# Optimization experiments

Measured on AMD Instinct MI355X. Metric: run time of the kernel, lower is better.

## Reference

```python
"""Hybrid decoder block (Griffin-style gated parallel merge of two token mixers).

Per layer:
  h = h + W_mix_out( sigmoid(g_attn) * Y_attn + sigmoid(g_conv) * Y_conv )
      where u = RMSNorm(h), a single combined projection u @ W_in yields
      [q | k | v | conv_z | conv_B | conv_C | g_attn | g_conv];
      Y_attn = W_attn_proj( sliding-window GQA with rotary and per-head sinks )
      Y_conv = W_conv_proj( B * causal_depthwise_conv3( C * z ) )
  h = h + CrossAttn(RMSNorm(h), RMSNorm(mem))         (4 heads, 256 memory tokens)
  h = h + SwiGLU(RMSNorm(h))
final: RMSNorm(h)

Inputs:  x (BATCH, SEQ, D_MODEL), mem (BATCH, 256, D_MODEL), per-layer weights
         stacked on a leading DEPTH axis.
Output:  (BATCH, SEQ, D_MODEL)
"""
import jax, jax.numpy as jnp
from jax import lax
import numpy as np

D_MODEL = 2048
BATCH = 4
SEQ = 4096
DEPTH = 1

MEM_TOKENS = 256
HEAD_DIM = 64
N_Q_HEADS = 16
N_KV_HEADS = 4
Q_PER_KV = N_Q_HEADS // N_KV_HEADS
ATTN_WIDTH = N_Q_HEADS * HEAD_DIM
KV_WIDTH = N_KV_HEADS * HEAD_DIM
WINDOW = 128
BLOCK = 128
ROPE_THETA = 10000.0
CONV_WIDTH = 1024
CONV_K = 3
X_HEADS = 4
X_HEAD_DIM = 128
X_WIDTH = X_HEADS * X_HEAD_DIM
FFN_HIDDEN = -(-(8 * D_MODEL) // (3 * 256)) * 256
EPS = 1e-6
IN_SIZES = (ATTN_WIDTH, KV_WIDTH, KV_WIDTH, CONV_WIDTH, CONV_WIDTH, CONV_WIDTH, D_MODEL, D_MODEL)
IN_WIDTH = ATTN_WIDTH + 2 * KV_WIDTH + 3 * CONV_WIDTH + 2 * D_MODEL


def rms_norm(x, g):
    xf = x.astype(jnp.float32)
    y = xf * lax.rsqrt(jnp.mean(xf * xf, axis=-1, keepdims=True) + EPS)
    return (y * g.astype(jnp.float32)).astype(x.dtype)


def rope(x, positions):
    half = HEAD_DIM // 2
    inv_freq = ROPE_THETA ** (-jnp.arange(half, dtype=jnp.float32) / half)
    ang = positions.astype(jnp.float32)[:, None] * inv_freq[None, :]
    cos = jnp.cos(ang)[None, :, None, :]
    sin = jnp.sin(ang)[None, :, None, :]
    xf = x.astype(jnp.float32)
    x1, x2 = xf[..., :half], xf[..., half:]
    out = jnp.concatenate([x1 * cos - x2 * sin, x2 * cos + x1 * sin], axis=-1)
    return out.astype(x.dtype)


def _with_prev_block(t):
    pad = [(0, 0)] * t.ndim
    pad[1] = (1, 0)
    prev = jnp.pad(t, pad)[:, :-1]
    return jnp.concatenate([prev, t], axis=2)


def sliding_window_attention(q, k, v, sinks):
    b, t = q.shape[0], q.shape[1]
    nb = t // BLOCK
    qb = q.reshape(b, nb, BLOCK, N_KV_HEADS, Q_PER_KV, HEAD_DIM)
    kband = _with_prev_block(k.reshape(b, nb, BLOCK, N_KV_HEADS, HEAD_DIM))
    vband = _with_prev_block(v.reshape(b, nb, BLOCK, N_KV_HEADS, HEAD_DIM))
    scale = HEAD_DIM ** -0.5
    s = jnp.einsum('bnqhgd,bnkhd->bnhgqk', qb, kband).astype(jnp.float32) * scale
    blk = jnp.arange(nb)[:, None]
    q_pos = blk * BLOCK + jnp.arange(BLOCK)[None, :]
    k_pos = (blk - 1) * BLOCK + jnp.arange(2 * BLOCK)[None, :]
    diff = q_pos[:, :, None] - k_pos[:, None, :]
    valid = (diff >= 0) & (diff < WINDOW) & (k_pos[:, None, :] >= 0)
    s = jnp.where(valid[None, :, None, None, :, :], s, -jnp.inf)
    sink = sinks.astype(jnp.float32).reshape(N_KV_HEADS, Q_PER_KV)[None, None, :, :, None, None]
    m = jnp.maximum(jnp.max(s, axis=-1, keepdims=True), sink)
    p = jnp.exp(s - m)
    p = p / (jnp.sum(p, axis=-1, keepdims=True) + jnp.exp(sink - m))
    o = jnp.einsum('bnhgqk,bnkhd->bnqhgd', p.astype(v.dtype), vband)
    return o.reshape(b, t, ATTN_WIDTH)


def short_gated_conv(z, gate_b, gate_c, conv_w):
    t = z.shape[1]
    cz = gate_c * z
    zp = jnp.pad(cz, ((0, 0), (CONV_K - 1, 0), (0, 0)))
    y = conv_w[0] * zp[:, 0:t]
    for j in range(1, CONV_K):
        y = y + conv_w[j] * zp[:, j:j + t]
    return gate_b * y


def cross_attention(u, mem_n, w_xq, w_xkv, w_xo):
    b, t = u.shape[0], u.shape[1]
    q = (u @ w_xq).reshape(b, t, X_HEADS, X_HEAD_DIM)
    kv = mem_n @ w_xkv
    k = kv[..., :X_WIDTH].reshape(b, -1, X_HEADS, X_HEAD_DIM)
    v = kv[..., X_WIDTH:].reshape(b, -1, X_HEADS, X_HEAD_DIM)
    s = jnp.einsum('bthd,bmhd->bhtm', q, k).astype(jnp.float32) * (X_HEAD_DIM ** -0.5)
    p = jax.nn.softmax(s, axis=-1)
    o = jnp.einsum('bhtm,bmhd->bthd', p.astype(v.dtype), v).reshape(b, t, X_WIDTH)
    return o @ w_xo


def setup_inputs(seed: int = 0) -> dict:
    key = jax.random.key(seed)
    ks = jax.random.split(key, 20)
    f32 = jnp.float32

    def w(k, shape, fan_in):
        return jax.random.normal(k, shape, f32) * (fan_in ** -0.5)

    def gain(k, shape):
        return 1.0 + 0.01 * jax.random.normal(k, shape, f32)

    return {
        "x": jax.random.normal(ks[0], (BATCH, SEQ, D_MODEL), f32),
        "mem": jax.random.normal(ks[1], (BATCH, MEM_TOKENS, D_MODEL), f32),
        "g_mix": gain(ks[2], (DEPTH, D_MODEL)),
        "w_in": w(ks[3], (DEPTH, D_MODEL, IN_WIDTH), D_MODEL),
        "conv_w": w(ks[4], (DEPTH, CONV_K, CONV_WIDTH), CONV_K),
        "attn_sinks": 0.5 * jax.random.normal(ks[5], (DEPTH, N_Q_HEADS), f32),
        "w_attn_proj": w(ks[6], (DEPTH, ATTN_WIDTH, D_MODEL), ATTN_WIDTH),
        "w_conv_proj": w(ks[7], (DEPTH, CONV_WIDTH, D_MODEL), CONV_WIDTH),
        "w_mix_out": w(ks[8], (DEPTH, D_MODEL, D_MODEL), D_MODEL),
        "g_xattn": gain(ks[9], (DEPTH, D_MODEL)),
        "g_mem": gain(ks[10], (DEPTH, D_MODEL)),
        "w_xq": w(ks[11], (DEPTH, D_MODEL, X_WIDTH), D_MODEL),
        "w_xkv": w(ks[12], (DEPTH, D_MODEL, 2 * X_WIDTH), D_MODEL),
        "w_xo": w(ks[13], (DEPTH, X_WIDTH, D_MODEL), X_WIDTH),
        "g_ffn": gain(ks[14], (DEPTH, D_MODEL)),
        "w_ffn_in": w(ks[15], (DEPTH, D_MODEL, 2 * FFN_HIDDEN), D_MODEL),
        "w_ffn_out": w(ks[16], (DEPTH, FFN_HIDDEN, D_MODEL), FFN_HIDDEN),
        "g_final": gain(ks[17], (D_MODEL,)),
    }


def reference(x, mem, g_mix, w_in, conv_w, attn_sinks, w_attn_proj, w_conv_proj, w_mix_out,
              g_xattn, g_mem, w_xq, w_xkv, w_xo, g_ffn, w_ffn_in, w_ffn_out, g_final):
    b, t = x.shape[0], x.shape[1]
    positions = jnp.arange(t, dtype=jnp.int32)
    split_points = np.cumsum(IN_SIZES)[:-1].tolist()
    h = x
    for l in range(DEPTH):
        u = rms_norm(h, g_mix[l])
        proj = u @ w_in[l]
        q, k, v, z, gb, gc, gate_a, gate_c = jnp.split(proj, split_points, axis=-1)
        q = rope(q.reshape(b, t, N_Q_HEADS, HEAD_DIM), positions)
        k = rope(k.reshape(b, t, N_KV_HEADS, HEAD_DIM), positions)
        v = v.reshape(b, t, N_KV_HEADS, HEAD_DIM)
        y_attn = sliding_window_attention(q, k, v, attn_sinks[l]) @ w_attn_proj[l]
        y_conv = short_gated_conv(z, gb, gc, conv_w[l]) @ w_conv_proj[l]
        merged = jax.nn.sigmoid(gate_a) * y_attn + jax.nn.sigmoid(gate_c) * y_conv
        h = h + merged @ w_mix_out[l]
        u = rms_norm(h, g_xattn[l])
        mem_n = rms_norm(mem, g_mem[l])
        h = h + cross_attention(u, mem_n, w_xq[l], w_xkv[l], w_xo[l])
        u = rms_norm(h, g_ffn[l])
        hid = u @ w_ffn_in[l]
        h = h + (jax.nn.silu(hid[..., :FFN_HIDDEN]) * hid[..., FFN_HIDDEN:]) @ w_ffn_out[l]
    return rms_norm(h, g_final)
```

## Files before the change

kernel.hip:

```cpp
#include <hip/hip_runtime.h>
#include <hip/hip_cooperative_groups.h>
#include <cstdio>
#include <cstdint>
namespace cg = cooperative_groups;
#ifndef USE_CG_FIRST
#define USE_CG_FIRST 1
#endif
namespace pg8 {
#define PG8_LAS __attribute__((address_space(3)))
typedef unsigned short bf16_t;
typedef short bf16x8 __attribute__((ext_vector_type(8)));
typedef float f32x4 __attribute__((ext_vector_type(4)));
typedef unsigned u32x4 __attribute__((ext_vector_type(4)));
constexpr int BM = 256, BK = 64, HALF = 128, HTB = HALF * BK * 2  , STAGE_BYTES = 8 * HTB, NXCD = 8, WGM = 8;

__host__ __device__ __forceinline__ int lds_byte(int r, int c) { const int st = (r >> 4) * 2 + (c >> 5), rr = r & 15, cc = c & 31, ob = rr * 64 + cc * 2; return st * 1024 + (ob ^ (((ob >> 9) & 1) << 5)); }
__host__ __device__ __forceinline__ void stage_rc(int b, int& R, int& C) { const int st = b / 1024, sb = b % 1024, swz = sb ^ (((sb >> 9) & 1) << 5); R = (st >> 1) * 16 + swz / 64; C = (st & 1) * 32 + (swz % 64) / 2; }
__host__ __device__ __forceinline__ int perm32(int rho) { const int n = rho >> 4, i = rho & 15; return 8 * (i >> 2) + 4 * n + (i & 3); }

struct Unit { int pm, pn; };
struct Gemm { const bf16_t* A; const bf16_t* Bt; int M, N, K; };

struct StaticOrder {
    int nM, nN, nwg, G, c;
    __host__ __device__ void init(int M, int N, int G_, int c_) { nM = M / BM; nN = N / BM; nwg = nM * nN; G = G_; c = c_; }
    __host__ __device__ bool next(int i, Unit& u) const {
        const long L = (long)i * G + c; if (L >= nwg) return false;
        int wgid = (int)L; { const int q = nwg / NXCD, r = nwg % NXCD, xcd = wgid % NXCD, off = wgid / NXCD; wgid = (xcd < r ? xcd * (q + 1) : r * (q + 1) + (xcd - r) * q) + off; }
        const int nig = WGM * nN, gid = wgid / nig, fm = gid * WGM, gsz = (nM - fm) < WGM ? (nM - fm) : WGM;
        u.pm = fm + ((wgid % nig) % gsz); u.pn = (wgid % nig) / gsz; return true;
    }
    __device__ __forceinline__ void a_ready(const Unit&) const {}
    __device__ __forceinline__ void done(const Unit&) const {}
};

__device__ __forceinline__ unsigned cvt_pk_bf16(float lo, float hi) { unsigned r; asm volatile("v_cvt_pk_bf16_f32 %0, %1, %2" : "=v"(r) : "v"(lo), "v"(hi)); return r; }
typedef float f32x2 __attribute__((ext_vector_type(2)));
template <class Epi, class Sched, bool ALIGN_EPI = false, bool SP2 = false>
__device__ __forceinline__ void gemm_phase(PG8_LAS unsigned char* lds, const Gemm g, const Sched& S, const Epi& E) {
    const int tid = threadIdx.x, wid = __builtin_amdgcn_readfirstlane(tid >> 6), lane = tid & 63, wr = wid >> 2, wc = wid & 3, fr = lane & 15, fq = lane >> 4;
    const int K = g.K, nt = K / BK;
    unsigned voffA[2], voffB[2];
#pragma unroll
    for (int i = 0; i < 2; ++i) { int R, C; stage_rc(tid * 16 + i * 8192, R, C); const int Rb = Epi::PERM ? ((R & ~31) + perm32(R & 31)) : R;
        voffA[i] = (unsigned)(R * K + C) * 2u; voffB[i] = (unsigned)(Rb * K + C) * 2u; }
    const size_t kstep = (size_t)(BK * 2);
    const size_t hstep = (size_t)HALF * K * 2;
    const size_t tstep = 2 * hstep;
    const unsigned ldsw = (unsigned)wid * 1024u;
    const int aoff = lds_byte(wr * 64 + fr, fq * 8), boff = lds_byte(wc * 32 + fr, fq * 8);
#define PG8_SA(b, h) (((b) * 2 + (h)) * HTB)
#define PG8_SB(b, h) ((4 + (b) * 2 + (h)) * HTB)
#define PG8_STAGE(bufoff, gbase, voff) do { _Pragma("unroll") for (int _i = 0; _i < 2; ++_i) \
        __builtin_amdgcn_global_load_lds((const unsigned*)((const char*)(gbase) + (voff)[_i]), (PG8_LAS unsigned*)(lds + (bufoff) + ldsw + _i * 8192), 16, 0, 0); } while (0)
#define PG8_LDA(dst, b, h) do { _Pragma("unroll") for (int m = 0; m < 4; ++m) _Pragma("unroll") for (int k = 0; k < 2; ++k) dst[m][k] = *(const PG8_LAS bf16x8*)(lds + PG8_SA(b, h) + aoff + m * 2048 + k * 1024); } while (0)
#define PG8_LDB(dst, b, h) do { _Pragma("unroll") for (int n = 0; n < 2; ++n) _Pragma("unroll") for (int k = 0; k < 2; ++k) dst[n][k] = *(const PG8_LAS bf16x8*)(lds + PG8_SB(b, h) + boff + n * 2048 + k * 1024); } while (0)
#define PG8_MMA(ai, bj, At, Bt) do { __builtin_amdgcn_s_setprio(1); _Pragma("unroll") for (int m = 0; m < 4; ++m) _Pragma("unroll") for (int n = 0; n < 2; ++n) _Pragma("unroll") for (int k = 0; k < 2; ++k) \
        acc[ai][bj][m][n] = __builtin_amdgcn_mfma_f32_16x16x32_bf16(Bt[n][k], At[m][k], acc[ai][bj][m][n], 0, 0, 0); __builtin_amdgcn_s_setprio(0); } while (0)
#define PG8_WAIT_V(n) asm volatile("s_waitcnt vmcnt(" #n ")" ::: "memory")
#define PG8_WAIT_L(n) asm volatile("s_waitcnt lgkmcnt(" #n ")" ::: "memory")
#define PG8_BAR __builtin_amdgcn_s_barrier()
#define PG8_SCHED __builtin_amdgcn_sched_barrier(0)
    Unit cur, nxt; int ui = 0;
    if (!S.next(0, cur)) return;
    f32x4 acc[2][2][4][2];
#pragma unroll
    for (int a = 0; a < 2; ++a)
#pragma unroll
        for (int b = 0; b < 2; ++b)
#pragma unroll
            for (int m = 0; m < 4; ++m)
#pragma unroll
                for (int n = 0; n < 2; ++n) acc[a][b][m][n] = (f32x4){0.f, 0.f, 0.f, 0.f};
    bf16x8 At[4][2], B0[2][2], B1[2][2];
    const char* cA = (const char*)g.A + (size_t)cur.pm * tstep; const char* cB = (const char*)g.Bt + (size_t)cur.pn * tstep;
    S.a_ready(cur);
    if constexpr (SP2) {
        PG8_STAGE(PG8_SB(0, 0), cB, voffB); PG8_STAGE(PG8_SB(0, 1), cB + hstep, voffB); PG8_STAGE(PG8_SA(0, 0), cA, voffA); PG8_STAGE(PG8_SA(0, 1), cA + hstep, voffA);
        if (wr == 1) PG8_BAR;
        PG8_WAIT_V(2); PG8_BAR;
        PG8_STAGE(PG8_SB(1, 0), cB + kstep, voffB); PG8_STAGE(PG8_SA(1, 0), cA + kstep, voffA); PG8_STAGE(PG8_SB(1, 1), cB + hstep + kstep, voffB);
        PG8_WAIT_V(6); PG8_BAR;
    } else {
        PG8_STAGE(PG8_SB(0, 0), cB, voffB); PG8_STAGE(PG8_SA(0, 0), cA, voffA); PG8_STAGE(PG8_SB(0, 1), cB + hstep, voffB); PG8_STAGE(PG8_SA(0, 1), cA + hstep, voffA);
        if (wr == 1) PG8_BAR;
        PG8_WAIT_V(4); PG8_BAR;
        PG8_STAGE(PG8_SB(1, 0), cB + kstep, voffB); PG8_STAGE(PG8_SA(1, 0), cA + kstep, voffA); PG8_STAGE(PG8_SB(1, 1), cB + hstep + kstep, voffB);
        PG8_WAIT_V(6); PG8_BAR;
    }
// ... 131 lines not shown
        for (int ai = 0; ai < 2; ++ai)
#pragma unroll
            for (int m = 0; m < 4; ++m) { const int row = row0 + ai * HALF + m * 16; const float r = (ss ? rstd_of(ss, row) : 1.0f) * scale;
#pragma unroll
                for (int bj = 0; bj < 2; ++bj) *(u32x4*)(O + (size_t)row * ldc + col0 + bj * HALF) = pack8(acc[ai][bj][m][0] * r, acc[ai][bj][m][1] * r); }
    }
};
struct EpiFfn {
    static constexpr bool PERM = true, AFTER_DRAIN = false;
    bf16_t* O; const float* ss;
    __device__ __forceinline__ void operator()(const f32x4 (&acc)[2][2][4][2], const Unit& u, int wr, int wc, int fr, int fq) const {
        const int row0 = u.pm * BM + wr * 64 + fr, col0 = u.pn * HALF + wc * 32 + 8 * fq;
#pragma unroll
        for (int ai = 0; ai < 2; ++ai)
#pragma unroll
            for (int m = 0; m < 4; ++m) { const int row = row0 + ai * HALF + m * 16; const float r = rstd_of(ss, row);
                const f32x4 g0 = acc[ai][0][m][0] * r, g1 = acc[ai][0][m][1] * r, u0 = acc[ai][1][m][0] * r, u1 = acc[ai][1][m][1] * r;
                *(u32x4*)(O + (size_t)row * 5632 + col0) = pack8(g0 * sigmoid4(g0) * u0, g1 * sigmoid4(g1) * u1); }
    }
};
struct EpiT1 {
    static constexpr bool PERM = true, AFTER_DRAIN = false;
    float* T1; const bf16_t* sa;
    __device__ __forceinline__ void operator()(const f32x4 (&acc)[2][2][4][2], const Unit& u, int wr, int wc, int fr, int fq) const {
        const int row0 = u.pm * BM + wr * 64 + fr, col0 = u.pn * BM + wc * 32 + 8 * fq;
#pragma unroll
        for (int ai = 0; ai < 2; ++ai) {
            u32x4 g[4][2];
#pragma unroll
            for (int m = 0; m < 4; ++m)
#pragma unroll
                for (int bj = 0; bj < 2; ++bj) g[m][bj] = *(const u32x4*)(sa + (size_t)(row0 + ai * HALF + m * 16) * 2048 + col0 + bj * HALF);
#pragma unroll
            for (int m = 0; m < 4; ++m) { const size_t off = (size_t)(row0 + ai * HALF + m * 16) * 2048 + col0;
#pragma unroll
                for (int bj = 0; bj < 2; ++bj) { f32x4 g0, g1; unpack8(g[m][bj], g0, g1);
                    *(f32x4*)(T1 + off + bj * HALF) = g0 * acc[ai][bj][m][0]; *(f32x4*)(T1 + off + bj * HALF + 4) = g1 * acc[ai][bj][m][1]; } }
        }
    }
};
struct EpiMerged {
    static constexpr bool PERM = true, AFTER_DRAIN = false;
    const float* T1; const bf16_t* sc; bf16_t* O;
    __device__ __forceinline__ void operator()(const f32x4 (&acc)[2][2][4][2], const Unit& u, int wr, int wc, int fr, int fq) const {
        const int row0 = u.pm * BM + wr * 64 + fr, col0 = u.pn * BM + wc * 32 + 8 * fq;
#pragma unroll
        for (int ai = 0; ai < 2; ++ai)
#pragma unroll
            for (int mh = 0; mh < 2; ++mh) {
                u32x4 g[2][2]; f32x4 t[2][2][2];
#pragma unroll
                for (int mm = 0; mm < 2; ++mm)
#pragma unroll
                    for (int bj = 0; bj < 2; ++bj) { const size_t off = (size_t)(row0 + ai * HALF + (2 * mh + mm) * 16) * 2048 + col0 + bj * HALF;
                        g[mm][bj] = *(const u32x4*)(sc + off); t[mm][bj][0] = *(const f32x4*)(T1 + off); t[mm][bj][1] = *(const f32x4*)(T1 + off + 4); }
#pragma unroll
                for (int mm = 0; mm < 2; ++mm)
#pragma unroll
                    for (int bj = 0; bj < 2; ++bj) { const int m = 2 * mh + mm; const size_t off = (size_t)(row0 + ai * HALF + m * 16) * 2048 + col0 + bj * HALF; f32x4 g0, g1; unpack8(g[mm][bj], g0, g1);
                        *(u32x4*)(O + off) = pack8(t[mm][bj][0] + g0 * acc[ai][bj][m][0], t[mm][bj][1] + g1 * acc[ai][bj][m][1]); }
            }
    }
};
struct EpiRes {
    static constexpr bool PERM = true, AFTER_DRAIN = false;
    const float* base; float* out; bf16_t* ob; float* ss; int rmask;
    __device__ __forceinline__ void operator()(const f32x4 (&acc)[2][2][4][2], const Unit& u, int wr, int wc, int fr, int fq) const {
        const int row0 = u.pm * BM + wr * 64 + fr, col0 = u.pn * BM + wc * 32 + 8 * fq;
#pragma unroll
        for (int ai = 0; ai < 2; ++ai)
#pragma unroll
        for (int mh = 0; mh < 2; ++mh) {
            f32x4 pre[2][2][2];
#pragma unroll
            for (int mm = 0; mm < 2; ++mm)
#pragma unroll
                for (int bj = 0; bj < 2; ++bj) { const float* bp = base + (size_t)(row0 + ai * HALF + (2 * mh + mm) * 16) * 2048 + col0 + bj * HALF; pre[mm][bj][0] = *(const f32x4*)bp; pre[mm][bj][1] = *(const f32x4*)(bp + 4); }
#pragma unroll
            for (int mm = 0; mm < 2; ++mm) { const int m = 2 * mh + mm; const int row = row0 + ai * HALF + m * 16; const size_t off = (size_t)row * 2048 + col0, offo = (size_t)(row & rmask) * 2048 + col0; float s = 0.f;
#pragma unroll
                for (int bj = 0; bj < 2; ++bj) { const f32x4 h0 = pre[mm][bj][0] + acc[ai][bj][m][0], h1 = pre[mm][bj][1] + acc[ai][bj][m][1];
                    *(f32x4*)(out + offo + bj * HALF) = h0; *(f32x4*)(out + offo + bj * HALF + 4) = h1;
                    if (ob) *(u32x4*)(ob + off + bj * HALF) = pack8(h0, h1);
                    s += (h0[0] * h0[0] + h0[1] * h0[1]) + (h0[2] * h0[2] + h0[3] * h0[3]) + (h1[0] * h1[0] + h1[1] * h1[1]) + (h1[2] * h1[2] + h1[3] * h1[3]); }
                if (ss) { s += __shfl_xor(s, 16); s += __shfl_xor(s, 32); if (fq == 0) atomicAdd(ss + row, s); } }
        }
    }
};
struct EpiNull {
    static constexpr bool PERM = true, AFTER_DRAIN = false;
    float* O;
    __device__ __forceinline__ void operator()(const f32x4 (&acc)[2][2][4][2], const Unit& u, int wr, int wc, int fr, int fq) const {
        f32x4 s = (f32x4){0.f, 0.f, 0.f, 0.f};
#pragma unroll
        for (int ai = 0; ai < 2; ++ai)
#pragma unroll
            for (int bj = 0; bj < 2; ++bj)
#pragma unroll
                for (int m = 0; m < 4; ++m) { s += acc[ai][bj][m][0]; s += acc[ai][bj][m][1]; }
        *(f32x4*)(O + ((size_t)(u.pm * 64 + u.pn) % 4096) * 2048 + threadIdx.x * 4) = s;
    }
};
}

#define LAS __attribute__((address_space(3)))
typedef unsigned short bf16;
typedef unsigned u32x4 __attribute__((ext_vector_type(4)));
typedef unsigned u32x2 __attribute__((ext_vector_type(2)));
typedef float f32x4 __attribute__((ext_vector_type(4)));
typedef float f32x16 __attribute__((ext_vector_type(16)));
typedef short bf16x8 __attribute__((ext_vector_type(8)));
typedef short s16x4 __attribute__((ext_vector_type(4)));
constexpr int NWAVES = 8, NTHREADS = 512;
constexpr int D = 2048, SEQ = 4096, M = 16384, MEMT = 256, MM = 1024, INW = 8704, FFN = 5632, XW = 512;
constexpr float EPS = 1e-6f;
constexpr float LOG2E = 1.4426950408889634f;
constexpr size_t MiB = 1u << 20;
constexpr size_t WS_SS = 0;
constexpr size_t WS_BAR = 256 * 1024;
constexpr size_t WS_ROPE = 1 * MiB;
constexpr size_t WS_MEMN = 2 * MiB;
constexpr size_t WS_KV = 6 * MiB;
constexpr size_t WS_W = 8 * MiB;
constexpr size_t WS_WIN = WS_W;
constexpr size_t WS_WFI = WS_WIN + 34 * MiB;
constexpr size_t WS_WFO = WS_WFI + 44 * MiB;
constexpr size_t WS_WMO = WS_WFO + 22 * MiB;
constexpr size_t WS_WAP = WS_WMO + 8 * MiB;
constexpr size_t WS_WCP = WS_WAP + 4 * MiB;
constexpr size_t WS_WXQ = WS_WCP + 4 * MiB;
constexpr size_t WS_WKV = WS_WXQ + 2 * MiB;
constexpr size_t WS_WXO = WS_WKV + 4 * MiB;
constexpr size_t WS_ACT0 = WS_WXO + 2 * MiB;
static_assert(WS_ACT0 == 132 * MiB, "ws map");
constexpr size_t WS_XB = WS_ACT0;
constexpr size_t WS_Q = WS_XB + 64 * MiB;
constexpr size_t WS_K = WS_Q + 32 * MiB;
constexpr size_t WS_V = WS_K + 8 * MiB;
constexpr size_t WS_CZ = WS_V + 8 * MiB;
constexpr size_t WS_GB = WS_CZ + 32 * MiB;
constexpr size_t WS_SA = WS_GB + 32 * MiB;
constexpr size_t WS_SC = WS_SA + 64 * MiB;
constexpr size_t WS_HB = WS_SC + 64 * MiB;
constexpr size_t WS_ACT = WS_CZ;
constexpr size_t WS_END = WS_HB + 64 * MiB;
constexpr int LDS_BYTES = 147456;

__device__ __forceinline__ float wave_sum(float v) {
#pragma unroll
    for (int o = 1; o < 64; o <<= 1) v += __shfl_xor(v, o);
    return v;
}
__device__ __forceinline__ unsigned f2bf(float f) { unsigned u = __builtin_bit_cast(unsigned, f); return (u + 0x7fffu + ((u >> 16) & 1u)) >> 16; }
__device__ __forceinline__ unsigned pk2(float lo, float hi) { return f2bf(lo) | (f2bf(hi) << 16); }
__device__ __forceinline__ float bflo(unsigned w) { return __uint_as_float(w << 16); }
__device__ __forceinline__ float bfhi(unsigned w) { return __uint_as_float(w & 0xffff0000u); }
__device__ __forceinline__ int crow(int r, int hi) { return (r & 3) + 8 * (r >> 2) + 4 * hi; }
typedef short v4i16_t __attribute__((ext_vector_type(4)));
__device__ __forceinline__ s16x4 vtr(const LAS unsigned char* p) { return __builtin_bit_cast(s16x4, __builtin_amdgcn_ds_read_tr16_b64_v4i16((LAS v4i16_t*)p)); }
#define MFMA32(a, b, c) __builtin_amdgcn_mfma_f32_32x32x16_bf16((a), (b), (c), 0, 0, 0)

__device__ __forceinline__ int src_in(int n) {
    if (n < 1280) { const int p = n & 63; return (n & ~63) + (p & 3) + 4 * (p >> 3) + 32 * ((p >> 2) & 1); }
    if (n < 1536) return n;
    if (n < 3584) { const int it = (n - 1536) >> 8, c = (n - 1536) & 255; return c < 128 ? 1536 + 128 * it + c : 3584 + 128 * it + (c - 128); }
    if (n < 4608) return 2560 + (n - 3584);
// ... 246 lines not shown
#define XB_TMO      128
#define XB_XCNT(j)  (256  + 64 * (j))
#define XB_XSUB(j)  (1280 + 64 * (j))
#define XB_XGEN(j)  (2304 + 64 * (j))
#define XB_TOP      3328
#define XB_TOPGEN   3392
#define XCD_BAR_WORDS 3456
#define XB_SPIN_CAP (1u << 18)

__device__ __forceinline__ unsigned xb_ld(unsigned* p)              { return __hip_atomic_load(p, __ATOMIC_RELAXED, __HIP_MEMORY_SCOPE_AGENT); }
__device__ __forceinline__ unsigned xb_add(unsigned* p, unsigned v) { return __hip_atomic_fetch_add(p, v, __ATOMIC_RELAXED, __HIP_MEMORY_SCOPE_AGENT); }
__device__ __forceinline__ unsigned xb_xcc_id() { return (unsigned)__builtin_amdgcn_s_getreg((3 << 11) | 20) & 0xFu; }
#define XB_SPIN(cond, bar) do { unsigned _sp = 0; while (cond) { __builtin_amdgcn_s_sleep(1); \
    if ((++_sp & 255u) == 0u) { if (xb_ld(&(bar)[XB_TMO])) break; if (_sp > XB_SPIN_CAP) { atomicAdd(&(bar)[XB_TMO], 1u); break; } } } } while (0)

struct XcdBarrier {
    unsigned* bar; unsigned x;
    volatile LAS unsigned* st;
};

__device__ __forceinline__ XcdBarrier xcd_barrier_post(unsigned* bar, volatile LAS unsigned* st) {
    XcdBarrier b; b.bar = bar; b.x = xb_xcc_id(); b.st = st;
    if (threadIdx.x == 0) (void)xb_add(&bar[XB_XCNT(b.x)], 1u);
    return b;
}
__device__ __forceinline__ void xcd_barrier_complete(unsigned* bar, unsigned x, unsigned& nloc, unsigned& nx) {
    const unsigned G = gridDim.x * gridDim.y * gridDim.z;
    unsigned sum, cnt, mine, sp = 0u;
    for (;;) {
        sum = 0u; cnt = 0u; mine = 0u;
#pragma unroll
        for (unsigned j = 0; j < 16; ++j) { const unsigned c = xb_ld(&bar[XB_XCNT(j)]); sum += c; cnt += (c > 0u) ? 1u : 0u; mine = (j == x) ? c : mine; }
        if (sum == G) break;
        __builtin_amdgcn_s_sleep(1);
        if ((++sp & 255u) == 0u) { if (xb_ld(&bar[XB_TMO])) break; if (sp > XB_SPIN_CAP) { atomicAdd(&bar[XB_TMO], 1u); break; } }
    }
    nloc = mine > 0u ? mine : 1u; nx = cnt > 0u ? cnt : 1u;
}

__device__ __forceinline__ void xcd_barrier(const XcdBarrier& b) {
    asm volatile("s_waitcnt vmcnt(0)" ::: "memory");
    __syncthreads();
    if (threadIdx.x == 0) {
        unsigned* bar = b.bar;
        __builtin_amdgcn_s_waitcnt(0);
        unsigned nloc = b.st[0], nx = b.st[1];
        if (nloc == 0u) { xcd_barrier_complete(bar, b.x, nloc, nx); b.st[0] = nloc; b.st[1] = nx; }
        const unsigned old = xb_add(&bar[XB_XSUB(b.x)], 1u);
        const unsigned gen = old / nloc;
        if (old + 1u == (gen + 1u) * nloc) {
            __builtin_amdgcn_fence(__ATOMIC_RELEASE, "agent");
            asm volatile("s_waitcnt vmcnt(0)" ::: "memory");
            const unsigned og = xb_add(&bar[XB_TOP], 1u);
            const unsigned tg = og / nx;
            if (og + 1u == (tg + 1u) * nx) xb_add(&bar[XB_TOPGEN], 1u);
            else XB_SPIN(xb_ld(&bar[XB_TOPGEN]) == tg, bar);
            __builtin_amdgcn_fence(__ATOMIC_ACQUIRE, "agent");
            xb_add(&bar[XB_XGEN(b.x)], 1u);
            asm volatile("s_waitcnt vmcnt(0)" ::: "memory");
        } else {
            XB_SPIN(xb_ld(&bar[XB_XGEN(b.x)]) == gen, bar);
            __builtin_amdgcn_fence(__ATOMIC_ACQUIRE, "agent");
            asm volatile("s_waitcnt vmcnt(0)" ::: "memory");
        }
    }
    __syncthreads();
}

#ifndef REP_SYNC
#define REP_SYNC 0
#endif
#ifndef REP_PH
#define REP_PH -1
#endif
struct Ctx {
    const Args* a; LAS unsigned char* lds; int G, bx, vcu, gw, NGW, tid, lane, wave;
};
#define WSP(T, off) ((T*)(c.a->ws + (off)))
__device__ __forceinline__ void ph1(const Ctx& c) {
    using namespace pg8;
    { Gemm g{WSP(bf16, WS_XB), WSP(const bf16, WS_WIN), M, INW, D}; StaticOrder S; S.init(M, INW, c.G, c.bx);
      EpiIn E{WSP(bf16, WS_Q), WSP(bf16, WS_K), WSP(bf16, WS_V), WSP(bf16, WS_CZ), WSP(bf16, WS_GB), WSP(bf16, WS_SA), WSP(bf16, WS_SC), WSP(const float, WS_SS), WSP(const float, WS_ROPE)};
      gemm_phase<EpiIn, StaticOrder, true, true>(c.lds, g, S, E); }
    { Gemm g{WSP(bf16, WS_MEMN), WSP(const bf16, WS_WKV), MM, 1024, D}; StaticOrder S; S.init(MM, 1024, c.G, c.bx);
      EpiScale E{WSP(bf16, WS_KV), nullptr, 1024, 1.0f};
      gemm_phase<EpiScale, StaticOrder, true, true>(c.lds, g, S, E); }
}
__device__ __forceinline__ void ph2(const Ctx& c, bool dry) {
    bf16* O = dry ? WSP(bf16, WS_HB) : WSP(bf16, WS_Q); bf16* cv = dry ? WSP(bf16, WS_HB + 32 * MiB) : WSP(bf16, WS_GB);
    for (int u = c.bx; u < 512; u += c.G) swa_unit(c.lds, u, WSP(const bf16, WS_Q), O, WSP(const bf16, WS_K), WSP(const bf16, WS_V), c.a->in[5]);
    conv_items(WSP(const bf16, WS_CZ), WSP(const bf16, WS_GB), cv, c.a->in[4], c.vcu * NTHREADS + c.tid, c.G * NTHREADS);
}
__device__ __forceinline__ void ph3(const Ctx& c) {
    using namespace pg8;
    { Gemm g{WSP(bf16, WS_Q), WSP(const bf16, WS_WAP), M, D, 1024}; StaticOrder S; S.init(M, D, c.G, c.bx);
      EpiT1 E{c.a->out, WSP(const bf16, WS_SA)};
      gemm_phase<EpiT1, StaticOrder, true, true>(c.lds, g, S, E); }
    { Gemm g{WSP(bf16, WS_GB), WSP(const bf16, WS_WCP), M, D, 1024}; StaticOrder S; S.init(M, D, c.G, c.bx);
      EpiMerged E{c.a->out, WSP(const bf16, WS_SC), WSP(bf16, WS_XB)};
      gemm_phase<EpiMerged, StaticOrder, true, true>(c.lds, g, S, E); }
}
__device__ __forceinline__ void ph4(const Ctx& c, bool with_ss) {
    using namespace pg8;
    Gemm g{WSP(bf16, WS_XB), WSP(const bf16, WS_WMO), M, D, D}; StaticOrder S; S.init(M, D, c.G, c.bx);
    EpiRes E{c.a->in[0], c.a->out, WSP(bf16, WS_HB), with_ss ? WSP(float, WS_SS) + M : nullptr, 0x7fffffff};
    gemm_phase<EpiRes, StaticOrder, true, true>(c.lds, g, S, E);
}
__device__ __forceinline__ void ph5(const Ctx& c) {
    using namespace pg8;
    Gemm g{WSP(bf16, WS_HB), WSP(const bf16, WS_WXQ), M, XW, D}; StaticOrder S; S.init(M, XW, c.G, c.bx);
    EpiScale E{WSP(bf16, WS_Q), WSP(const float, WS_SS) + M, XW, XSCALE};
    gemm_phase<EpiScale, StaticOrder, true, true>(c.lds, g, S, E);
}
__device__ __forceinline__ void ph6(const Ctx& c, bool dry) { bf16* O = dry ? WSP(bf16, WS_XB) : WSP(bf16, WS_Q); for (int u = c.bx; u < 256; u += c.G) xattn_unit(c.lds, u, WSP(const bf16, WS_Q), O, WSP(const bf16, WS_KV)); }
__device__ __forceinline__ void ph7(const Ctx& c, bool dry) {
    using namespace pg8;
    Gemm g{WSP(bf16, WS_Q), WSP(const bf16, WS_WXO), M, D, XW}; StaticOrder S; S.init(M, D, c.G, c.bx);
    EpiRes E{c.a->out, dry ? WSP(float, WS_XB) : c.a->out, dry ? nullptr : WSP(bf16, WS_HB), dry ? nullptr : WSP(float, WS_SS) + 2 * M, dry ? 8191 : 0x7fffffff};
    gemm_phase<EpiRes, StaticOrder, true, true>(c.lds, g, S, E);
}
__device__ __forceinline__ void ph8(const Ctx& c) {
    using namespace pg8;
    Gemm g{WSP(bf16, WS_HB), WSP(const bf16, WS_WFI), M, 2 * FFN, D}; StaticOrder S; S.init(M, 2 * FFN, c.G, c.bx);
    EpiFfn E{WSP(bf16, WS_ACT), WSP(const float, WS_SS) + 2 * M};
    gemm_phase<EpiFfn, StaticOrder, true, true>(c.lds, g, S, E);
}
#ifndef REP_NULL
#define REP_NULL -1
#endif
template <int K_, int N_> __device__ __forceinline__ void ph_null(const Ctx& c, size_t a_off, size_t w_off) {
    using namespace pg8;
    Gemm g{WSP(bf16, a_off), WSP(const bf16, w_off), M, N_, K_}; StaticOrder S; S.init(M, N_, c.G, c.bx);
    EpiNull E{WSP(float, WS_XB)};
    gemm_phase<EpiNull, StaticOrder, true, true>(c.lds, g, S, E);
}
__device__ __forceinline__ void ph9(const Ctx& c, bool dry) {
    using namespace pg8;
    Gemm g{WSP(bf16, WS_ACT), WSP(const bf16, WS_WFO), M, D, FFN}; StaticOrder S; S.init(M, D, c.G, c.bx);
    EpiRes E{c.a->out, dry ? WSP(float, WS_XB) : c.a->out, nullptr, nullptr, dry ? 8191 : 0x7fffffff};
    gemm_phase<EpiRes, StaticOrder, true, true>(c.lds, g, S, E);
}
__device__ __forceinline__ void ph10(const Ctx& c, bool dry) {
    const float* gf = c.a->in[17];
    for (int m = c.gw; m < M; m += c.NGW) {
        f32x4* r = (f32x4*)(c.a->out + (size_t)m * D) + c.lane; f32x4* w = dry ? (f32x4*)(WSP(float, WS_XB) + (size_t)(m & 8191) * D) + c.lane : r; const f32x4* gr = (const f32x4*)gf + c.lane; f32x4 vv[8]; float s = 0.f;
#pragma unroll
        for (int j = 0; j < 8; ++j) { vv[j] = r[64 * j]; s += (vv[j].x * vv[j].x + vv[j].y * vv[j].y) + (vv[j].z * vv[j].z + vv[j].w * vv[j].w); }
        const float rs = __builtin_amdgcn_rsqf(wave_sum(s) * (1.0f / D) + EPS);
#pragma unroll
        for (int j = 0; j < 8; ++j) w[64 * j] = vv[j] * rs * gr[64 * j];
    }
}

__global__ void __launch_bounds__(NTHREADS, 2) fwd_mega(Args a) {
    extern __shared__ __attribute__((aligned(16))) unsigned char lds_raw[];
    Ctx c; c.a = &a; c.lds = (LAS unsigned char*)lds_raw;
    c.tid = threadIdx.x; c.lane = c.tid & 63; c.wave = __builtin_amdgcn_readfirstlane(c.tid >> 6);
    c.G = gridDim.x; c.bx = blockIdx.x;
    c.vcu = (c.G % 8 == 0) ? (c.bx % 8) * (c.G / 8) + c.bx / 8 : c.bx;
    c.gw = c.vcu * NWAVES + c.wave; c.NGW = c.G * NWAVES;
    volatile LAS unsigned* st = (volatile LAS unsigned*)(c.lds + LDS_BYTES - 64);
    if (c.tid < 16) st[c.tid] = 0u;
    __syncthreads();
    const XcdBarrier bar = xcd_barrier_post((unsigned*)(a.ws + WS_BAR), st);
#if USE_CG_FIRST
    cg::grid_group grid = cg::this_grid();
#endif
#define BAR() xcd_barrier(bar)
#define RUN(k, call) do { call; if (REP_PH == (k)) { BAR(); call; } } while (0)
    RUN(0, p0_prologue(a, c.lds, c.gw, c.NGW, c.wave, c.lane));
#if USE_CG_FIRST
    grid.sync();
#else
    BAR();
#endif
    RUN(1, ph1(c)); BAR();
    if (REP_PH == 2) { ph2(c, true); BAR(); }
    ph2(c, false); BAR();
    RUN(3, ph3(c)); BAR();
    if (REP_PH == 4) { ph4(c, false); BAR(); }
    if (REP_NULL == 4) { ph_null<D, D>(c, WS_XB, WS_WMO); BAR(); }
    ph4(c, true); BAR();
    RUN(5, ph5(c)); BAR();
    if (REP_PH == 6) { ph6(c, true); BAR(); }
    ph6(c, false); BAR();
    if (REP_PH == 7) { ph7(c, true); BAR(); }
    ph7(c, false); BAR();
    RUN(8, ph8(c)); BAR();
    if (REP_PH == 9) { ph9(c, true); BAR(); }
    if (REP_NULL == 9) { ph_null<FFN, D>(c, WS_ACT, WS_WFO); BAR(); }
    if (REP_NULL == 8) { ph_null<D, 2 * FFN>(c, WS_HB, WS_WFI); BAR(); }
    ph9(c, false); BAR();
    if (REP_PH == 10) { ph10(c, true); BAR(); }
    ph10(c, false);
    for (int rp = 0; rp < REP_SYNC; ++rp) BAR();
#undef RUN
#undef BAR
}

extern "C" void kernel_launch(void* const* d_in, const int* in_sizes, int n_in, void* d_out, int out_size, void* d_ws, size_t ws_size, hipStream_t stream) {
    static int grid = 0;
    if (grid == 0) {
        if (n_in != 18 || out_size != M * D || ws_size < WS_END) { fprintf(stderr, "kernel_launch: unexpected shapes (n_in %d out %d ws %zu)\n", n_in, out_size, ws_size); grid = -1; return; }
        int dev = 0, cus = 0, per_cu = 0;
        if (hipGetDevice(&dev) != hipSuccess || hipDeviceGetAttribute(&cus, hipDeviceAttributeMultiprocessorCount, dev) != hipSuccess) { grid = -1; return; }
        if (hipFuncSetAttribute((const void*)fwd_mega, hipFuncAttributeMaxDynamicSharedMemorySize, LDS_BYTES) != hipSuccess) { fprintf(stderr, "kernel_launch: hipFuncSetAttribute failed\n"); grid = -1; return; }
        if (hipOccupancyMaxActiveBlocksPerMultiprocessor(&per_cu, (const void*)fwd_mega, NTHREADS, LDS_BYTES) != hipSuccess || per_cu < 1) { fprintf(stderr, "kernel_launch: occupancy query says %d blocks per CU\n", per_cu); (void)hipGetLastError(); grid = -1; return; }
        grid = cus;
    }
    if (grid < 0) return;
    (void)hipMemsetAsync((char*)d_ws + WS_SS + (size_t)M * 4, 0, WS_BAR + 16384 - (size_t)M * 4, stream);
    Args a{};
    for (int i = 0; i < 18; ++i) a.in[i] = (const float*)d_in[i];
    a.out = (float*)d_out; a.ws = (unsigned char*)d_ws; a.ph_lo = 0; a.ph_hi = 11;
    void* args[] = {&a};
    hipError_t e = hipLaunchCooperativeKernel((const void*)fwd_mega, dim3(grid), dim3(NTHREADS), args, LDS_BYTES, stream);
    if (e != hipSuccess) fprintf(stderr, "kernel_launch: cooperative launch failed: %s (grid %d)\n", hipGetErrorString(e), grid);
}
```

Before: 2.162 ms.

## Carry residual stream in bf16 between phases, split ph3 with barrier, stagger KV GEMM

Adds a residual epilogue that reads the residual base as bf16 instead of fp32 and writes bf16 in place, used for the mix-out, cross-attention output and FFN-out phases. Intermediate residuals are no longer stored as fp32 in the output buffer, which cuts HBM traffic. Only the last phase writes fp32. The ph3 GEMMs are split by a grid barrier and now route the merged buffer through WS_SA. The memory KV GEMM work assignment is rotated by half the grid, and the first sync switches from the cooperative-groups grid sync to the custom XCD barrier. The risk is accuracy loss from rounding the residual stream to bf16 between sublayers, plus an extra barrier.

```diff
diff --git a/kernel.hip b/kernel.hip
--- a/kernel.hip
+++ b/kernel.hip
@@ -4,7 +4,7 @@
 #include <cstdint>
 namespace cg = cooperative_groups;
 #ifndef USE_CG_FIRST
-#define USE_CG_FIRST 1
+#define USE_CG_FIRST 0
 #endif
 namespace pg8 {
 #define PG8_LAS __attribute__((address_space(3)))
@@ -302,6 +302,29 @@
                 for (int bj = 0; bj < 2; ++bj) { const f32x4 h0 = pre[mm][bj][0] + acc[ai][bj][m][0], h1 = pre[mm][bj][1] + acc[ai][bj][m][1];
                     *(f32x4*)(out + offo + bj * HALF) = h0; *(f32x4*)(out + offo + bj * HALF + 4) = h1;
                     if (ob) *(u32x4*)(ob + off + bj * HALF) = pack8(h0, h1);
+                    s += (h0[0] * h0[0] + h0[1] * h0[1]) + (h0[2] * h0[2] + h0[3] * h0[3]) + (h1[0] * h1[0] + h1[1] * h1[1]) + (h1[2] * h1[2] + h1[3] * h1[3]); }
+                if (ss) { s += __shfl_xor(s, 16); s += __shfl_xor(s, 32); if (fq == 0) atomicAdd(ss + row, s); } }
+        }
+    }
+};
+struct EpiResB {
+    static constexpr bool PERM = true, AFTER_DRAIN = false;
+    const bf16_t* base; bf16_t* ob; float* outf; float* ss; int rmask;
+    __device__ __forceinline__ void operator()(const f32x4 (&acc)[2][2][4][2], const Unit& u, int wr, int wc, int fr, int fq) const {
+        const int row0 = u.pm * BM + wr * 64 + fr, col0 = u.pn * BM + wc * 32 + 8 * fq;
+#pragma unroll
+        for (int ai = 0; ai < 2; ++ai) {
+            u32x4 pre[4][2];
+#pragma unroll
+            for (int m = 0; m < 4; ++m)
+#pragma unroll
+                for (int bj = 0; bj < 2; ++bj) pre[m][bj] = *(const u32x4*)(base + (size_t)(row0 + ai * HALF + m * 16) * 2048 + col0 + bj * HALF);
+#pragma unroll
+            for (int m = 0; m < 4; ++m) { const int row = row0 + ai * HALF + m * 16; const size_t off = (size_t)row * 2048 + col0, offo = (size_t)(row & rmask) * 2048 + col0; float s = 0.f;
+#pragma unroll
+                for (int bj = 0; bj < 2; ++bj) { f32x4 b0, b1; unpack8(pre[m][bj], b0, b1); const f32x4 h0 = b0 + acc[ai][bj][m][0], h1 = b1 + acc[ai][bj][m][1];
+                    if (outf) { *(f32x4*)(outf + offo + bj * HALF) = h0; *(f32x4*)(outf + offo + bj * HALF + 4) = h1; }
+                    if (ob) *(u32x4*)(ob + offo + bj * HALF) = pack8(h0, h1);
                     s += (h0[0] * h0[0] + h0[1] * h0[1]) + (h0[2] * h0[2] + h0[3] * h0[3]) + (h1[0] * h1[0] + h1[1] * h1[1]) + (h1[2] * h1[2] + h1[3] * h1[3]); }
                 if (ss) { s += __shfl_xor(s, 16); s += __shfl_xor(s, 32); if (fq == 0) atomicAdd(ss + row, s); } }
         }
@@ -714,7 +737,7 @@
     { Gemm g{WSP(bf16, WS_XB), WSP(const bf16, WS_WIN), M, INW, D}; StaticOrder S; S.init(M, INW, c.G, c.bx);
       EpiIn E{WSP(bf16, WS_Q), WSP(bf16, WS_K), WSP(bf16, WS_V), WSP(bf16, WS_CZ), WSP(bf16, WS_GB), WSP(bf16, WS_SA), WSP(bf16, WS_SC), WSP(const float, WS_SS), WSP(const float, WS_ROPE)};
       gemm_phase<EpiIn, StaticOrder, true, true>(c.lds, g, S, E); }
-    { Gemm g{WSP(bf16, WS_MEMN), WSP(const bf16, WS_WKV), MM, 1024, D}; StaticOrder S; S.init(MM, 1024, c.G, c.bx);
+    { Gemm g{WSP(bf16, WS_MEMN), WSP(const bf16, WS_WKV), MM, 1024, D}; StaticOrder S; S.init(MM, 1024, c.G, (c.bx + c.G / 2) % c.G);
       EpiScale E{WSP(bf16, WS_KV), nullptr, 1024, 1.0f};
       gemm_phase<EpiScale, StaticOrder, true, true>(c.lds, g, S, E); }
 }
@@ -723,20 +746,23 @@
     for (int u = c.bx; u < 512; u += c.G) swa_unit(c.lds, u, WSP(const bf16, WS_Q), O, WSP(const bf16, WS_K), WSP(const bf16, WS_V), c.a->in[5]);
     conv_items(WSP(const bf16, WS_CZ), WSP(const bf16, WS_GB), cv, c.a->in[4], c.vcu * NTHREADS + c.tid, c.G * NTHREADS);
 }
-__device__ __forceinline__ void ph3(const Ctx& c) {
+__device__ __forceinline__ void ph3a(const Ctx& c) {
     using namespace pg8;
-    { Gemm g{WSP(bf16, WS_Q), WSP(const bf16, WS_WAP), M, D, 1024}; StaticOrder S; S.init(M, D, c.G, c.bx);
-      EpiT1 E{c.a->out, WSP(const bf16, WS_SA)};
-      gemm_phase<EpiT1, StaticOrder, true, true>(c.lds, g, S, E); }
-    { Gemm g{WSP(bf16, WS_GB), WSP(const bf16, WS_WCP), M, D, 1024}; StaticOrder S; S.init(M, D, c.G, c.bx);
-      EpiMerged E{c.a->out, WSP(const bf16, WS_SC), WSP(bf16, WS_XB)};
-      gemm_phase<EpiMerged, StaticOrder, true, true>(c.lds, g, S, E); }
+    Gemm g{WSP(bf16, WS_Q), WSP(const bf16, WS_WAP), M, D, 1024}; StaticOrder S; S.init(M, D, c.G, c.bx);
+    EpiT1 E{c.a->out, WSP(const bf16, WS_SA)};
+    gemm_phase<EpiT1, StaticOrder, true, true>(c.lds, g, S, E);
+}
+__device__ __forceinline__ void ph3b(const Ctx& c) {
+    using namespace pg8;
+    Gemm g{WSP(bf16, WS_GB), WSP(const bf16, WS_WCP), M, D, 1024}; StaticOrder S; S.init(M, D, c.G, c.bx);
+    EpiMerged E{c.a->out, WSP(const bf16, WS_SC), WSP(bf16, WS_SA)};
+    gemm_phase<EpiMerged, StaticOrder, true, true>(c.lds, g, S, E);
 }
 __device__ __forceinline__ void ph4(const Ctx& c, bool with_ss) {
     using namespace pg8;
-    Gemm g{WSP(bf16, WS_XB), WSP(const bf16, WS_WMO), M, D, D}; StaticOrder S; S.init(M, D, c.G, c.bx);
-    EpiRes E{c.a->in[0], c.a->out, WSP(bf16, WS_HB), with_ss ? WSP(float, WS_SS) + M : nullptr, 0x7fffffff};
-    gemm_phase<EpiRes, StaticOrder, true, true>(c.lds, g, S, E);
+    Gemm g{WSP(bf16, WS_SA), WSP(const bf16, WS_WMO), M, D, D}; StaticOrder S; S.init(M, D, c.G, c.bx);
+    EpiResB E{WSP(const bf16, WS_XB), WSP(bf16, WS_HB), nullptr, with_ss ? WSP(float, WS_SS) + M : nullptr, 0x7fffffff};
+    gemm_phase<EpiResB, StaticOrder, true, true>(c.lds, g, S, E);
 }
 __device__ __forceinline__ void ph5(const Ctx& c) {
     using namespace pg8;
@@ -748,8 +774,8 @@
 __device__ __forceinline__ void ph7(const Ctx& c, bool dry) {
     using namespace pg8;
     Gemm g{WSP(bf16, WS_Q), WSP(const bf16, WS_WXO), M, D, XW}; StaticOrder S; S.init(M, D, c.G, c.bx);
-    EpiRes E{c.a->out, dry ? WSP(float, WS_XB) : c.a->out, dry ? nullptr : WSP(bf16, WS_HB), dry ? nullptr : WSP(float, WS_SS) + 2 * M, dry ? 8191 : 0x7fffffff};
-    gemm_phase<EpiRes, StaticOrder, true, true>(c.lds, g, S, E);
+    EpiResB E{WSP(const bf16, WS_HB), dry ? WSP(bf16, WS_XB) : WSP(bf16, WS_HB), nullptr, dry ? nullptr : WSP(float, WS_SS) + 2 * M, dry ? 8191 : 0x7fffffff};
+    gemm_phase<EpiResB, StaticOrder, true, true>(c.lds, g, S, E);
 }
 __device__ __forceinline__ void ph8(const Ctx& c) {
     using namespace pg8;
@@ -769,8 +795,8 @@
 __device__ __forceinline__ void ph9(const Ctx& c, bool dry) {
     using namespace pg8;
     Gemm g{WSP(bf16, WS_ACT), WSP(const bf16, WS_WFO), M, D, FFN}; StaticOrder S; S.init(M, D, c.G, c.bx);
-    EpiRes E{c.a->out, dry ? WSP(float, WS_XB) : c.a->out, nullptr, nullptr, dry ? 8191 : 0x7fffffff};
-    gemm_phase<EpiRes, StaticOrder, true, true>(c.lds, g, S, E);
+    EpiResB E{WSP(const bf16, WS_HB), nullptr, dry ? WSP(float, WS_XB) : c.a->out, nullptr, dry ? 8191 : 0x7fffffff};
+    gemm_phase<EpiResB, StaticOrder, true, true>(c.lds, g, S, E);
 }
 __device__ __forceinline__ void ph10(const Ctx& c, bool dry) {
     const float* gf = c.a->in[17];
@@ -809,9 +835,8 @@
     RUN(1, ph1(c)); BAR();
     if (REP_PH == 2) { ph2(c, true); BAR(); }
     ph2(c, false); BAR();
-    RUN(3, ph3(c)); BAR();
+    ph3a(c); BAR(); ph3b(c); BAR();
     if (REP_PH == 4) { ph4(c, false); BAR(); }
-    if (REP_NULL == 4) { ph_null<D, D>(c, WS_XB, WS_WMO); BAR(); }
     ph4(c, true); BAR();
     RUN(5, ph5(c)); BAR();
     if (REP_PH == 6) { ph6(c, true); BAR(); }
```

After: 1.976 ms. -8.6%, faster.
